# Kernel optimization log

Measured on AMD Instinct MI355X. Metric: run time of the kernel, lower is better.

The kernel has to match this reference:

```python
"""One inference step of a 1-layer hybrid streaming encoder (parallel head groups, Hymba-style).

Per layer: adaLN(c)-modulated RMSNorm -> ONE combined input projection whose columns are split between
  * forgetting-attention heads (FoX): q, k, v (8 heads x 64) and 8 per-head forget-gate logits
  * a short gated convolution group (LFM2 style): gates B, C and input u (512 channels = 8 groups x 64)
Each group's output is RMS-normalised, the two are concatenated and mapped by ONE output projection,
then an adaLN-gated residual add; then an adaLN-modulated squared-ReLU MLP; final adaLN RMSNorm.

Inputs:
  x_prompt (BATCH, SEQ, D_MODEL), x_sample (DEC_BATCH, DEC_SEQ, D_MODEL)
  cache_k, cache_v (DEPTH, DEC_BATCH, PAST_LEN, N_ATT_HEADS, HEAD_DIM)
  cache_logf       (DEPTH, DEC_BATCH, PAST_LEN, N_ATT_HEADS)   per-row log forget values
  cache_conv       (DEPTH, DEC_BATCH, CONV_WIDTH-1, CONV_DIM)  last conv input rows
  c_prompt (BATCH, D_MODEL), c_sample (DEC_BATCH, D_MODEL)      conditioning vectors
  weights (leading DEPTH axis for per-layer arrays)
Returns the tuple:
  (y_prompt (BATCH, SEQ, D_MODEL), y_sample (DEC_BATCH, DEC_SEQ, D_MODEL),
   new_k_prompt (DEPTH, BATCH, SEQ, H, HD), new_v_prompt (DEPTH, BATCH, SEQ, H, HD),
   new_logf_prompt (DEPTH, BATCH, SEQ, H), new_conv_prompt (DEPTH, BATCH, CONV_WIDTH-1, CONV_DIM),
   new_k_sample (DEPTH, DEC_BATCH, DEC_SEQ, H, HD), new_v_sample (DEPTH, DEC_BATCH, DEC_SEQ, H, HD),
   new_logf_sample (DEPTH, DEC_BATCH, DEC_SEQ, H), new_conv_sample (DEPTH, DEC_BATCH, CONV_WIDTH-1, CONV_DIM))
"""
import jax, jax.numpy as jnp
from jax import lax

D_MODEL = 1024
BATCH = 16
SEQ = 4096
DEPTH = 1
DEC_BATCH = 8
DEC_SEQ = 16
PAST_LEN = 4096

N_ATT_HEADS = 8
HEAD_DIM = 64
ATT_DIM = N_ATT_HEADS * HEAD_DIM
N_CONV_GROUPS = 8
CONV_DIM = N_CONV_GROUPS * HEAD_DIM
CONV_WIDTH = 3
D_FF = 4 * D_MODEL
Q_BLOCK = 128
NORM_EPS = 1e-6
PROJ_DIM = 3 * ATT_DIM + N_ATT_HEADS + 3 * CONV_DIM
ATT_SCALE = HEAD_DIM ** -0.5


def rmsnorm(x, g):
    xf = x.astype(jnp.float32)
    y = xf * lax.rsqrt(jnp.mean(xf * xf, axis=-1, keepdims=True) + NORM_EPS)
    return (y * g.astype(jnp.float32)).astype(x.dtype)


def modulate(h, shift, scale):
    return h * (1 + scale[:, None, :]) + shift[:, None, :]


def to_heads(t):
    return t.reshape(t.shape[:-1] + (N_ATT_HEADS, HEAD_DIM))


def mix_inputs(h, w_in, b_f):
    p = h @ w_in
    cuts = [ATT_DIM, 2 * ATT_DIM, 3 * ATT_DIM, 3 * ATT_DIM + N_ATT_HEADS,
            3 * ATT_DIM + N_ATT_HEADS + CONV_DIM, 3 * ATT_DIM + N_ATT_HEADS + 2 * CONV_DIM]
    q, k, v, fl, bg, cg, u = jnp.split(p, cuts, axis=-1)
    logf = jax.nn.log_sigmoid(fl.astype(jnp.float32) + b_f.astype(jnp.float32))
    return to_heads(q), to_heads(k), to_heads(v), logf, bg, cg * u


def fox_prompt(q, k, v, logf):
    B, S = q.shape[0], q.shape[1]
    nb = S // Q_BLOCK
    F = jnp.cumsum(logf, axis=1)
    Fk = F.transpose(0, 2, 1)[:, :, None, :]
    qb = q.reshape(B, nb, Q_BLOCK, N_ATT_HEADS, HEAD_DIM).transpose(1, 0, 2, 3, 4)
    Fqb = F.reshape(B, nb, Q_BLOCK, N_ATT_HEADS).transpose(1, 0, 3, 2)
    kpos = jnp.arange(S)

    def block(args):
        qi, fqi, bi = args
        s = jnp.einsum('bqhd,bkhd->bhqk', qi, k, preferred_element_type=jnp.float32) * ATT_SCALE
        s = s + fqi[..., None] - Fk
        qpos = bi * Q_BLOCK + jnp.arange(Q_BLOCK)
        s = jnp.where(kpos[None, :] <= qpos[:, None], s, -jnp.inf)
        p = jax.nn.softmax(s, axis=-1)
        return jnp.einsum('bhqk,bkhd->bqhd', p.astype(v.dtype), v)

    o = lax.map(block, (qb, Fqb, jnp.arange(nb)))
    return o.transpose(1, 0, 2, 3, 4).reshape(B, S, ATT_DIM)


def fox_sample(q, k, v, logf, ck, cv, clogf):
    B, T = q.shape[0], q.shape[1]
    P = ck.shape[1]
    k_all = jnp.concatenate([ck.astype(k.dtype), k], axis=1)
    v_all = jnp.concatenate([cv.astype(v.dtype), v], axis=1)
    F = jnp.cumsum(jnp.concatenate([clogf.astype(jnp.float32), logf], axis=1), axis=1)
    Fq = F[:, P:].transpose(0, 2, 1)[..., None]
    Fk = F.transpose(0, 2, 1)[:, :, None, :]
    s = jnp.einsum('bqhd,bkhd->bhqk', q, k_all, preferred_element_type=jnp.float32) * ATT_SCALE
    s = s + Fq - Fk
    mask = jnp.arange(P + T)[None, :] <= (P + jnp.arange(T))[:, None]
    s = jnp.where(mask, s, -jnp.inf)
    p = jax.nn.softmax(s, axis=-1)
    o = jnp.einsum('bhqk,bkhd->bqhd', p.astype(v_all.dtype), v_all)
    return o.reshape(B, T, ATT_DIM)


def short_conv(u, prev, w_conv):
    ue = jnp.concatenate([prev.astype(u.dtype), u], axis=1)
    y = lax.conv_general_dilated(ue, w_conv[:, None, :].astype(u.dtype), window_strides=(1,),
                                 padding='VALID', dimension_numbers=('NWC', 'WIO', 'NWC'),
                                 feature_group_count=CONV_DIM)
    return y, ue[:, -(CONV_WIDTH - 1):]


def run_layer(x, c, w_ada, b_ada, g1, g2, w_in, b_f, w_conv, g_att, g_conv, w_out, w_up, w_down,
              attend, conv_prev):
    sh1, sc1, gt1, sh2, sc2, gt2 = jnp.split(jax.nn.silu(c) @ w_ada + b_ada, 6, axis=-1)
    h = modulate(rmsnorm(x, g1), sh1, sc1)
    q, k, v, logf, bg, u = mix_inputs(h, w_in, b_f)
    att = attend(q, k, v, logf)
    cv, conv_state = short_conv(u, conv_prev, w_conv)
    merged = jnp.concatenate([rmsnorm(att, g_att), rmsnorm(bg * cv, g_conv)], axis=-1)
    x = x + gt1[:, None, :] * (merged @ w_out)
    h = modulate(rmsnorm(x, g2), sh2, sc2)
    x = x + gt2[:, None, :] * (jnp.square(jax.nn.relu(h @ w_up)) @ w_down)
    return x, k, v, logf, conv_state


def setup_inputs(seed: int = 0) -> dict:
    key = jax.random.key(seed)
    ks = jax.random.split(key, 24)

    def nrm(k, shape, scale=1.0):
        return jax.random.normal(k, shape, jnp.float32) * scale

    return {
        'x_prompt': nrm(ks[0], (BATCH, SEQ, D_MODEL)),
        'x_sample': nrm(ks[1], (DEC_BATCH, DEC_SEQ, D_MODEL)),
        'cache_k': nrm(ks[2], (DEPTH, DEC_BATCH, PAST_LEN, N_ATT_HEADS, HEAD_DIM)),
        'cache_v': nrm(ks[3], (DEPTH, DEC_BATCH, PAST_LEN, N_ATT_HEADS, HEAD_DIM)),
        'cache_logf': jax.nn.log_sigmoid(3.0 + nrm(ks[4], (DEPTH, DEC_BATCH, PAST_LEN, N_ATT_HEADS))),
        'cache_conv': nrm(ks[5], (DEPTH, DEC_BATCH, CONV_WIDTH - 1, CONV_DIM), 0.5),
        'c_prompt': nrm(ks[6], (BATCH, D_MODEL)),
        'c_sample': nrm(ks[7], (DEC_BATCH, D_MODEL)),
        'w_ada': nrm(ks[8], (DEPTH, D_MODEL, 6 * D_MODEL), 0.2 * D_MODEL ** -0.5),
        'b_ada': nrm(ks[9], (DEPTH, 6 * D_MODEL), 0.01),
        'g_norm1': 1.0 + nrm(ks[10], (DEPTH, D_MODEL), 0.05),
        'g_norm2': 1.0 + nrm(ks[11], (DEPTH, D_MODEL), 0.05),
        'w_in': nrm(ks[12], (DEPTH, D_MODEL, PROJ_DIM), D_MODEL ** -0.5),
        'b_f': 3.0 + nrm(ks[13], (DEPTH, N_ATT_HEADS), 0.5),
        'w_conv': nrm(ks[14], (DEPTH, CONV_WIDTH, CONV_DIM), CONV_WIDTH ** -0.5),
        'g_attn_out': 1.0 + nrm(ks[15], (DEPTH, ATT_DIM), 0.05),
        'g_conv_out': 1.0 + nrm(ks[16], (DEPTH, CONV_DIM), 0.05),
        'w_out': nrm(ks[17], (DEPTH, D_MODEL, D_MODEL), D_MODEL ** -0.5),
        'w_up': nrm(ks[18], (DEPTH, D_MODEL, D_FF), D_MODEL ** -0.5),
        'w_down': nrm(ks[19], (DEPTH, D_FF, D_MODEL), D_FF ** -0.5),
        'w_ada_final': nrm(ks[20], (D_MODEL, 2 * D_MODEL), 0.2 * D_MODEL ** -0.5),
        'b_ada_final': nrm(ks[21], (2 * D_MODEL,), 0.01),
        'g_final': 1.0 + nrm(ks[22], (D_MODEL,), 0.05),
    }


def reference(x_prompt, x_sample, cache_k, cache_v, cache_logf, cache_conv, c_prompt, c_sample,
              w_ada, b_ada, g_norm1, g_norm2, w_in, b_f, w_conv, g_attn_out, g_conv_out, w_out,
              w_up, w_down, w_ada_final, b_ada_final, g_final):
    xp, xs = x_prompt, x_sample
    kp, vp, lp, cp = [], [], [], []
    ksl, vsl, lsl, csl = [], [], [], []
    for l in range(DEPTH):
        lw = (w_ada[l], b_ada[l], g_norm1[l], g_norm2[l], w_in[l], b_f[l], w_conv[l],
              g_attn_out[l], g_conv_out[l], w_out[l], w_up[l], w_down[l])
        prev0 = jnp.zeros((xp.shape[0], CONV_WIDTH - 1, CONV_DIM), xp.dtype)
        xp, k1, v1, f1, s1 = run_layer(xp, c_prompt, *lw, fox_prompt, prev0)
        ck, cv, cf = cache_k[l], cache_v[l], cache_logf[l]
        attend_s = lambda q, k, v, f, ck=ck, cv=cv, cf=cf: fox_sample(q, k, v, f, ck, cv, cf)
        xs, k2, v2, f2, s2 = run_layer(xs, c_sample, *lw, attend_s, cache_conv[l])
        kp.append(k1); vp.append(v1); lp.append(f1); cp.append(s1)
        ksl.append(k2); vsl.append(v2); lsl.append(f2); csl.append(s2)

    def final(x, c):
        sh, sc = jnp.split(jax.nn.silu(c) @ w_ada_final + b_ada_final, 2, axis=-1)
        return modulate(rmsnorm(x, g_final), sh, sc)

    y_prompt = final(xp, c_prompt)
    y_sample = final(xs, c_sample)
    return (y_prompt, y_sample,
            jnp.stack(kp), jnp.stack(vp), jnp.stack(lp), jnp.stack(cp),
            jnp.stack(ksl), jnp.stack(vsl), jnp.stack(lsl), jnp.stack(csl))
```

## Files before the change

kernel.hip:

```cpp
#include <hip/hip_runtime.h>
#include <hip/hip_cooperative_groups.h>
#include <cstdio>
#include <cstdint>
#include <cmath>
namespace cg = cooperative_groups;

constexpr int MP = 65536;
constexpr int MS = 128;
constexpr int MPAD = 65792;
constexpr int DMODEL = 1024, FFD = 4096, NIN = 3072, PROJ = 3080;
constexpr float NORM_EPS = 1e-6f;
constexpr float LOG2E = 1.4426950408889634f;
constexpr float QSCALE = 0.125f * 1.4426950408889634f;
constexpr size_t O_YP = 0, O_YS = 67108864, O_KP = 67239936, O_VP = 100794368, O_LP = 134348800, O_CP = 134873088,
                 O_KS = 134889472, O_VS = 134955008, O_LS = 135020544, O_CS = 135021568;
constexpr size_t MiB = 1u << 20;
constexpr size_t WS_WIN = 0, WS_WOUT = 6 * MiB, WS_WUP = 8 * MiB, WS_WDN = 16 * MiB;
constexpr size_t WS_MOD = 24 * MiB, WS_MODF = 24 * MiB + 640 * 1024, WS_GM2 = 24 * MiB + 896 * 1024, WS_BU = 25 * MiB;
constexpr size_t WS_FS = 26 * MiB, WS_FSS = 28 * MiB, WS_PART = 30 * MiB, WS_SS = 32 * MiB;
constexpr size_t WS_R1 = 40 * MiB;
constexpr size_t R1_XN = WS_R1, R1_Q = WS_R1 + (size_t)MPAD * 2048;
constexpr size_t BUF512 = (size_t)MPAD * 512;
constexpr size_t WS_X1 = WS_R1 + 514 * MiB;
constexpr size_t WS_A2 = WS_X1 + 257 * MiB;
constexpr size_t WS_END = WS_A2 + 129 * MiB;
static_assert((size_t)MPAD * 8192 == 514 * MiB, "H size");

namespace pg8 {
#define PG8_LAS __attribute__((address_space(3)))
typedef unsigned short bf16_t;
typedef short bf16x8 __attribute__((ext_vector_type(8)));
typedef float f32x4 __attribute__((ext_vector_type(4)));
typedef unsigned u32x4 __attribute__((ext_vector_type(4)));
constexpr int BM = 256, BK = 64, HALF = 128, HTB = HALF * BK * 2  , STAGE_BYTES = 8 * HTB, NXCD = 8, WGM = 8;

__host__ __device__ __forceinline__ int lds_byte(int r, int c) { const int st = (r >> 4) * 2 + (c >> 5), rr = r & 15, cc = c & 31, ob = rr * 64 + cc * 2; return st * 1024 + (ob ^ (((ob >> 9) & 1) << 5)); }
__host__ __device__ __forceinline__ void stage_rc(int b, int& R, int& C) { const int st = b / 1024, sb = b % 1024, swz = sb ^ (((sb >> 9) & 1) << 5); R = (st >> 1) * 16 + swz / 64; C = (st & 1) * 32 + (swz % 64) / 2; }
__host__ __device__ __forceinline__ int perm32(int rho) { const int n = rho >> 4, i = rho & 15; return 8 * (i >> 2) + 4 * n + (i & 3); }

struct Unit { int pm, pn; };
struct Gemm { const bf16_t* A; const bf16_t* Bt; int M, N, K; };

struct StaticOrder {
    int nM, nN, nwg, G, c;
    __host__ __device__ void init(int M, int N, int G_, int c_) { nM = M / BM; nN = N / BM; nwg = nM * nN; G = G_; c = c_; }
    __host__ __device__ bool next(int i, Unit& u) const {
        const long L = (long)i * G + c; if (L >= nwg) return false;
        int wgid = (int)L; { const int q = nwg / NXCD, r = nwg % NXCD, xcd = wgid % NXCD, off = wgid / NXCD; wgid = (xcd < r ? xcd * (q + 1) : r * (q + 1) + (xcd - r) * q) + off; }
        const int nig = WGM * nN, gid = wgid / nig, fm = gid * WGM, gsz = (nM - fm) < WGM ? (nM - fm) : WGM;
        u.pm = fm + ((wgid % nig) % gsz); u.pn = (wgid % nig) / gsz; return true;
    }
// ... 94 lines not shown
                }
            }
    }
};
struct EpiDown {
    static constexpr bool PERM = true, AFTER_DRAIN = false;
    const float* mod; float* X1;
    __device__ __forceinline__ void operator()(const f32x4 (&acc)[2][2][4][2], const Unit& u, int wr, int wc, int fr, int fq) const {
        const int col0 = u.pn * BM + wc * 32 + 8 * fq;
        const int row0 = u.pm * BM + wr * 64 + fr;
#pragma unroll
        for (int ai = 0; ai < 2; ++ai) {
            if (u.pm == 256 && ai == 1) continue;
#pragma unroll
            for (int m = 0; m < 4; ++m) {
                const int row = row0 + ai * HALF + m * 16;
                const int mr = (u.pm < 256) ? (u.pm >> 4) : 16 + 4 * wr + m;
                const float* gt = mod + (size_t)mr * 6144 + 5120;
                float* xr = X1 + (size_t)row * 1024;
#pragma unroll
                for (int bj = 0; bj < 2; ++bj) {
                    const int c = col0 + bj * HALF;
                    const f32x4 xa = *(const f32x4*)(xr + c), xb = *(const f32x4*)(xr + c + 4);
                    const f32x4 ga = *(const f32x4*)(gt + c), gb = *(const f32x4*)(gt + c + 4);
                    *(f32x4*)(xr + c) = xa + ga * acc[ai][bj][m][0]; *(f32x4*)(xr + c + 4) = xb + gb * acc[ai][bj][m][1];
                }
            }
        }
    }
};

template <class Epi, class Sched, bool ALIGN_EPI = false, bool SP2 = false>
__device__ __forceinline__ void gemm_phase(PG8_LAS unsigned char* lds, const Gemm g, const Sched& S, const Epi& E) {
    const int tid = threadIdx.x, wid = __builtin_amdgcn_readfirstlane(tid >> 6), lane = tid & 63, wr = wid >> 2, wc = wid & 3, fr = lane & 15, fq = lane >> 4;
    const int K = g.K, nt = K / BK;
    unsigned voffA[2], voffB[2];
#pragma unroll
    for (int i = 0; i < 2; ++i) { int R, C; stage_rc(tid * 16 + i * 8192, R, C); const int Rb = Epi::PERM ? ((R & ~31) + perm32(R & 31)) : R;
        voffA[i] = (unsigned)(R * K + C) * 2u; voffB[i] = (unsigned)(Rb * K + C) * 2u; }
    const size_t kstep = (size_t)(BK * 2);
    const size_t hstep = (size_t)HALF * K * 2;
    const size_t tstep = 2 * hstep;
    const unsigned ldsw = (unsigned)wid * 1024u;
    const int aoff = lds_byte(wr * 64 + fr, fq * 8), boff = lds_byte(wc * 32 + fr, fq * 8);
#define PG8_SA(b, h) (((b) * 2 + (h)) * HTB)
#define PG8_SB(b, h) ((4 + (b) * 2 + (h)) * HTB)
#define PG8_STAGE(bufoff, gbase, voff) do { _Pragma("unroll") for (int _i = 0; _i < 2; ++_i) \
        __builtin_amdgcn_global_load_lds((const unsigned*)((const char*)(gbase) + (voff)[_i]), (PG8_LAS unsigned*)(lds + (bufoff) + ldsw + _i * 8192), 16, 0, 0); } while (0)
#define PG8_LDA(dst, b, h) do { _Pragma("unroll") for (int m = 0; m < 4; ++m) _Pragma("unroll") for (int k = 0; k < 2; ++k) dst[m][k] = *(const PG8_LAS bf16x8*)(lds + PG8_SA(b, h) + aoff + m * 2048 + k * 1024); } while (0)
#define PG8_LDB(dst, b, h) do { _Pragma("unroll") for (int n = 0; n < 2; ++n) _Pragma("unroll") for (int k = 0; k < 2; ++k) dst[n][k] = *(const PG8_LAS bf16x8*)(lds + PG8_SB(b, h) + boff + n * 2048 + k * 1024); } while (0)
#define PG8_MMA(ai, bj, At, Bt) do { __builtin_amdgcn_s_setprio(1); _Pragma("unroll") for (int m = 0; m < 4; ++m) _Pragma("unroll") for (int n = 0; n < 2; ++n) _Pragma("unroll") for (int k = 0; k < 2; ++k) \
        acc[ai][bj][m][n] = __builtin_amdgcn_mfma_f32_16x16x32_bf16(Bt[n][k], At[m][k], acc[ai][bj][m][n], 0, 0, 0); __builtin_amdgcn_s_setprio(0); } while (0)
#define PG8_WAIT_V(n) asm volatile("s_waitcnt vmcnt(" #n ")" ::: "memory")
#define PG8_WAIT_L(n) asm volatile("s_waitcnt lgkmcnt(" #n ")" ::: "memory")
#define PG8_BAR __builtin_amdgcn_s_barrier()
#define PG8_SCHED __builtin_amdgcn_sched_barrier(0)
    Unit cur, nxt; int ui = 0;
    if (!S.next(0, cur)) return;
    f32x4 acc[2][2][4][2];
#pragma unroll
    for (int a = 0; a < 2; ++a)
#pragma unroll
        for (int b = 0; b < 2; ++b)
#pragma unroll
            for (int m = 0; m < 4; ++m)
#pragma unroll
                for (int n = 0; n < 2; ++n) acc[a][b][m][n] = (f32x4){0.f, 0.f, 0.f, 0.f};
// ... 178 lines not shown
    for (int r = 4; r < 16; r += 4) { a = max3f(a, p0[r], p0[r + 1]); b = max3f(b, p0[r + 2], p0[r + 3]); a = max3f(a, p1[r], p1[r + 1]); b = max3f(b, p1[r + 2], p1[r + 3]); }
    const float m = fmaxf(a, b);
    auto rr = __builtin_amdgcn_permlane32_swap(__float_as_uint(m), __float_as_uint(m), false, false);
    return fmaxf(__uint_as_float(rr[0]), __uint_as_float(rr[1]));
}
#define ATT_WAIT_BAR0() asm volatile("s_waitcnt vmcnt(0) lgkmcnt(0)\n\ts_barrier" ::: "memory")
__device__ __forceinline__ void qkt(f32x16& p0, f32x16& p1, const LAS char* Kslot, const bf16x8* qr, const f32x16& cin, int r32, int hi) {
    const LAS char* kb = Kslot + hi * 1024 + r32 * 16;
#pragma unroll
    for (int d0 = 0; d0 < 4; ++d0) {
        const bf16x8 b0 = *(const LAS bf16x8*)(kb + d0 * 2048);
        const bf16x8 b1 = *(const LAS bf16x8*)(kb + d0 * 2048 + 512);
        if (d0 == 0) { p0 = __builtin_amdgcn_mfma_f32_32x32x16_bf16(b0, qr[0], cin, 0, 0, 0); p1 = __builtin_amdgcn_mfma_f32_32x32x16_bf16(b1, qr[0], cin, 0, 0, 0); }
        else { p0 = __builtin_amdgcn_mfma_f32_32x32x16_bf16(b0, qr[d0], p0, 0, 0, 0); p1 = __builtin_amdgcn_mfma_f32_32x32x16_bf16(b1, qr[d0], p1, 0, 0, 0); }
    }
}
__device__ __forceinline__ void pv(f32x16* o, int vb, bf16x8 pa0, bf16x8 pa1, bf16x8 pa2, bf16x8 pa3) {
#pragma unroll
    for (int d0 = 0; d0 < 2; ++d0) { s16x4 lo[4], hi[4];
#pragma unroll
        for (int ks = 0; ks < 4; ++ks) {
            asm volatile("ds_read_b64_tr_b16 %0,%1 offset:%c2" : "=&v"(lo[ks]) : "v"(vb), "i"(d0 * 4096 + ks * 1024) : "memory");
            asm volatile("ds_read_b64_tr_b16 %0,%1 offset:%c2" : "=&v"(hi[ks]) : "v"(vb), "i"(d0 * 4096 + ks * 1024 + 512) : "memory"); }
        asm volatile("s_waitcnt lgkmcnt(0)" ::: "memory"); __builtin_amdgcn_sched_barrier(0);
#define ATT_PK(k) (bf16x8){lo[k][0], lo[k][1], lo[k][2], lo[k][3], hi[k][0], hi[k][1], hi[k][2], hi[k][3]}
        o[d0] = __builtin_amdgcn_mfma_f32_32x32x16_bf16(pa0, ATT_PK(0), o[d0], 0, 0, 0);
        o[d0] = __builtin_amdgcn_mfma_f32_32x32x16_bf16(pa1, ATT_PK(1), o[d0], 0, 0, 0);
        o[d0] = __builtin_amdgcn_mfma_f32_32x32x16_bf16(pa2, ATT_PK(2), o[d0], 0, 0, 0);
        o[d0] = __builtin_amdgcn_mfma_f32_32x32x16_bf16(pa3, ATT_PK(3), o[d0], 0, 0, 0);
#undef ATT_PK
    }
}
__device__ __forceinline__ void attn_unit(int b, int h, int qb, const bf16* Q, const bf16* __restrict__ K, const bf16* __restrict__ V, bf16* O, const float* __restrict__ F2g, LAS char* shm) {
    const int tid = threadIdx.x, lane = tid & 63, r32 = lane & 31, hi = lane >> 5; const int wid = __builtin_amdgcn_readfirstlane(tid >> 6);
    const long rowbase = (long)b * SEQ; const int q0 = qb * QB;
    const bf16* Qw = Q + (rowbase + q0 + wid * QBLK) * DM + h * D;
    const bf16* Kh = K + rowbase * DM + h * D, *Vh = V + rowbase * DM + h * D;
    const unsigned lds0 = (unsigned)(uintptr_t)shm;
    LAS float* wsf = (LAS float*)(shm + LDS_WS) + wid * 64;
    LAS float* Fl = (LAS float*)(shm + LDS_F);
    const bf16* ksrc = Kh + (long)lane * DM + wid * 8;
    const bf16* vsrc = Vh + (long)(16 * (wid & 3) + (lane >> 2)) * DM + (wid >> 2) * 32 + (lane & 3) * 8;
    const unsigned kdst = lds0 + LDS_K + wid * 1024, vdst = lds0 + LDS_V + wid * 1024;
#define DMA_K(t, slot) glds16(ksrc + (long)(t) * KVBLK * DM, (unsigned)__builtin_amdgcn_readfirstlane(kdst + (slot)))
#define DMA_V(t, slot) glds16(vsrc + (long)(t) * KVBLK * DM, (unsigned)__builtin_amdgcn_readfirstlane(vdst + (slot)))
    const int vb0 = (int)(lds0 + LDS_V) + ((lane >> 4) & 1) * 32 + (lane & 3) * 8 + (4 * hi + ((lane & 15) >> 2)) * 64;
    const int NT = (q0 + QB) / KVBLK;
    DMA_K(0, 0); DMA_V(0, 0);
    for (int i = tid; i < NT * 64; i += NTHR) Fl[i] = F2g[i];
    bf16x8 qr[4];
#pragma unroll
    for (int d0 = 0; d0 < 4; ++d0) qr[d0] = *reinterpret_cast<const bf16x8*>(&Qw[(long)r32 * DM + d0 * 16 + hi * 8]);
    const float fqv = F2g[q0 + wid * QBLK + r32];
    f32x16 cin;
#pragma unroll
    for (int r = 0; r < 16; ++r) cin[r] = fqv;
    float mrun = -1e30f, l_reg = 0.f; f32x16 o[2];
#pragma unroll
    for (int r = 0; r < 16; ++r) { o[0][r] = 0.f; o[1][r] = 0.f; }
    const int qrel = wid * QBLK + r32;
    for (int t = 0; t < NT; ++t) {
        const int slot = (t & 1) * SLOTB;
        ATT_WAIT_BAR0();
        if (t + 1 < NT) { DMA_K(t + 1, slot ^ SLOTB); DMA_V(t + 1, slot ^ SLOTB); }
        const int jb = t - (NT - 4);
        if (jb >= 0 && 64 * jb > wid * QBLK + 31) continue;
        f32x16 p0, p1;
        qkt(p0, p1, (const LAS char*)(shm + LDS_K + slot), qr, cin, r32, hi);
#pragma unroll
        for (int g = 0; g < 4; ++g) {
            const f32x4 f0 = *(const LAS f32x4*)(Fl + 64 * t + 8 * g + 4 * hi), f1 = *(const LAS f32x4*)(Fl + 64 * t + 32 + 8 * g + 4 * hi);
#pragma unroll
            for (int j = 0; j < 4; ++j) { p0[4 * g + j] -= f0[j]; p1[4 * g + j] -= f1[j]; }
        }
        if (jb >= 0) cmask(p0, p1, jb, qrel, hi);
        const float rm = rowmax(p0, p1);
        const float mn = fmaxf(mrun, rm), alpha = __builtin_amdgcn_exp2f(mrun - mn); mrun = mn;
        float sacc = 0.f;
#pragma unroll
        for (int r = 0; r < 16; ++r) { p0[r] = __builtin_amdgcn_exp2f(p0[r] - mn); p1[r] = __builtin_amdgcn_exp2f(p1[r] - mn); sacc += p0[r] + p1[r]; }
        l_reg = l_reg * alpha + sacc;
        if (hi == 0) wsf[r32] = alpha;
        u32x4 pw0, pw1, pw2, pw3;
        pw0 = (u32x4){pk2(p0[0], p0[1]), pk2(p0[2], p0[3]), pk2(p0[4], p0[5]), pk2(p0[6], p0[7])};
        pw1 = (u32x4){pk2(p0[8], p0[9]), pk2(p0[10], p0[11]), pk2(p0[12], p0[13]), pk2(p0[14], p0[15])};
        pw2 = (u32x4){pk2(p1[0], p1[1]), pk2(p1[2], p1[3]), pk2(p1[4], p1[5]), pk2(p1[6], p1[7])};
        pw3 = (u32x4){pk2(p1[8], p1[9]), pk2(p1[10], p1[11]), pk2(p1[12], p1[13]), pk2(p1[14], p1[15])};
        LDS_WAIT();
#pragma unroll
        for (int r = 0; r < 16; ++r) { const float f = wsf[crow(r, hi)]; o[0][r] *= f; o[1][r] *= f; }
        pv(o, vb0 + slot, __builtin_bit_cast(bf16x8, pw0), __builtin_bit_cast(bf16x8, pw1), __builtin_bit_cast(bf16x8, pw2), __builtin_bit_cast(bf16x8, pw3));
    }
    { auto rr = __builtin_amdgcn_permlane32_swap(__float_as_uint(l_reg), __float_as_uint(l_reg), false, false); l_reg = __uint_as_float(rr[0]) + __uint_as_float(rr[1]); }
    if (hi == 0) wsf[32 + r32] = l_reg; LDS_WAIT();
    float rli[16];
#pragma unroll
    for (int r = 0; r < 16; ++r) rli[r] = __builtin_amdgcn_rcpf(wsf[32 + crow(r, hi)]);
    bf16* Ow = O + (rowbase + q0 + wid * QBLK) * DM + h * D;
    { LAS bf16* stg = (LAS bf16*)(shm + LDS_OST) + wid * 2048;
#pragma unroll
      for (int r = 0; r < 16; ++r) { const int orow = crow(r, hi);
#pragma unroll
        for (int d0 = 0; d0 < 2; ++d0) stg[orow * 64 + d0 * 32 + r32] = (bf16)f2bf(o[d0][r] * rli[r]); }
      LDS_WAIT();
#pragma unroll
      for (int i = 0; i < 4; ++i) { const int row = i * 8 + (lane >> 3), ch = lane & 7; const u32x4 v = *(const LAS u32x4*)(stg + row * 64 + ch * 8); *(u32x4*)(Ow + (long)row * DM + ch * 8) = v; } }
    asm volatile("s_waitcnt vmcnt(0) lgkmcnt(0)\n\ts_barrier" ::: "memory");
#undef DMA_K
#undef DMA_V
}
}

__device__ __forceinline__ void attn_sample_unit(int b, int h, int sp, const Args& a, LAS char* shm) {
    const int tid = threadIdx.x, lane = tid & 63; const int wid = __builtin_amdgcn_readfirstlane(tid >> 6);
    LAS float* qs = (LAS float*)shm;
    LAS float* ps = (LAS float*)(shm + 4096) + wid * 1024;
    LAS float* red = (LAS float*)(shm + 4096 + 32768);
    const bf16* Qb = (const bf16*)(a.ws + R1_Q) + (size_t)(MP + 16 * b) * 512 + h * 64;
    for (int i = tid; i < 1024; i += NTHR) qs[i] = bf2f(Qb[(i >> 6) * 512 + (i & 63)]);
    const float* F = (const float*)(a.ws + WS_FSS) + (size_t)(b * 8 + h) * 4112;
    __syncthreads();
    float m[16], ll[16], o[16];
#pragma unroll
// ... 49 lines not shown
#pragma unroll
        for (int w = 0; w < 8; ++w) M = fmaxf(M, red[(w * 16 + i) * 66 + 64]);
        float L = 0.f, O0 = 0.f, O1 = 0.f;
#pragma unroll
        for (int w = 0; w < 8; ++w) { const float f = __builtin_amdgcn_exp2f(red[(w * 16 + i) * 66 + 64] - M); L += red[(w * 16 + i) * 66 + 65] * f; O0 += red[(w * 16 + i) * 66 + dd] * f; O1 += red[(w * 16 + i) * 66 + dd + 32] * f; }
        float* pp = (float*)(a.ws + WS_PART) + ((size_t)((b * 8 + h) * 4 + sp) * 16 + i) * 66;
        pp[dd] = O0; pp[dd + 32] = O1; if (dd == 0) { pp[64] = M; pp[65] = L; }
    }
    __syncthreads();
}

__device__ __forceinline__ void scan_seq(int seq, const Args& a, LAS float* sm) {
    const int tid = threadIdx.x, lane = tid & 63, wid = tid >> 6;
    const bool smp = seq >= 128; const int s = smp ? seq - 128 : seq; const int b = s >> 3, h = s & 7;
    const float* src = smp ? a.in[I_CLF] + (size_t)(b * 4096) * 8 + h : a.out + O_LP + (size_t)(b * 4096) * 8 + h;
    float v[8]; float run = 0.f;
#pragma unroll
    for (int i = 0; i < 8; ++i) { run += src[(size_t)(tid * 8 + i) * 8]; v[i] = run; }
    float inc = run;
#pragma unroll
    for (int o = 1; o < 64; o <<= 1) { const float t = __shfl_up(inc, o); if (lane >= o) inc += t; }
    if (lane == 63) sm[wid] = inc;
    __syncthreads();
    float off = inc - run;
    for (int w = 0; w < wid; ++w) off += sm[w];
    float* dst = smp ? (float*)(a.ws + WS_FSS) + (size_t)s * 4112 : (float*)(a.ws + WS_FS) + (size_t)s * 4096;
#pragma unroll
    for (int i = 0; i < 8; ++i) dst[tid * 8 + i] = (off + v[i]) * LOG2E;
    if (smp && tid == NTHR - 1) {
        float r2 = off + v[7];
        for (int i = 0; i < 16; ++i) { r2 += a.out[O_LS + (size_t)(b * 16 + i) * 8 + h]; dst[4096 + i] = r2 * LOG2E; }
    }
    __syncthreads();
}

__global__ void __launch_bounds__(NTHR, 2) hymba_fwd(Args a) {
    extern __shared__ __attribute__((aligned(16))) unsigned char lds_raw[];
    LAS unsigned char* lds = (LAS unsigned char*)lds_raw;
    cg::grid_group grid = cg::this_grid();
    const int tid = threadIdx.x, lane = tid & 63; const int wave = __builtin_amdgcn_readfirstlane(tid >> 6);
    const int G = gridDim.x, bx = blockIdx.x;
    const int vcu = (G % 8 == 0) ? (bx % 8) * (G / 8) + bx / 8 : bx;
    const int gw = vcu * NWAVES + wave, NGW = G * NWAVES;
    unsigned char* ws = a.ws;
    float* mod = (float*)(ws + WS_MOD); float* modf = (float*)(ws + WS_MODF); float* gm2 = (float*)(ws + WS_GM2); float* BU = (float*)(ws + WS_BU);
    bf16* Win_t = (bf16*)(ws + WS_WIN); bf16* Wout_t = (bf16*)(ws + WS_WOUT); bf16* Wup_t = (bf16*)(ws + WS_WUP); bf16* Wdn_t = (bf16*)(ws + WS_WDN);
    bf16* XN = (bf16*)(ws + R1_XN); bf16* QB = (bf16*)(ws + R1_Q); bf16* Hb = (bf16*)(ws + WS_R1);
    float* X1 = (float*)(ws + WS_X1); bf16* A2 = (bf16*)(ws + WS_A2); float* SS = (float*)(ws + WS_SS);

    {
        LAS float* A = (LAS float*)lds; LAS float* red = (LAS float*)(lds + 98304);
        for (int i = tid; i < 24 * 1024; i += NTHR) { const int r = i >> 10, k = i & 1023; const float c = (r < 16) ? a.in[I_CP][r * 1024 + k] : a.in[I_CS][(r - 16) * 1024 + k]; A[i] = c / (1.f + __expf(-c)); }
        __syncthreads();
        for (int grp = bx; grp < 256; grp += G) {
            const int col = grp * 32;
            if (col < 6144) gemv24_group(A, red, a.in[I_WADA], 6144, col, a.in[I_BADA], mod, 6144, tid);
            else gemv24_group(A, red, a.in[I_WADAF], 2048, col - 6144, a.in[I_BADAF], modf, 2048, tid);
        }
        __syncthreads();
    }
    {
        LAS float* scr = (LAS float*)(lds + wave * 16384);
        constexpr int I_IN = 16 * 96, I_OUT = 16 * 32, I_UP = 16 * 128, I_DN = 64 * 32, NITEMS = I_IN + I_OUT + I_UP + I_DN;
        for (int it = gw; it < NITEMS; it += NGW) {
            int r = it;
            if (r < I_IN) { const int kb = r / 96, nb = r % 96; transpose_item(a.in[I_WIN], PROJ, 1024, Win_t, 64 * kb, 32 * nb + (nb >= 48 ? 8 : 0), 32 * nb, scr, lane); continue; } r -= I_IN;
            if (r < I_OUT) { const int kb = r / 32, nb = r % 32; transpose_item(a.in[I_WOUT], 1024, 1024, Wout_t, 64 * kb, 32 * nb, 32 * nb, scr, lane); continue; } r -= I_OUT;
            if (r < I_UP) { const int kb = r / 128, nb = r % 128; transpose_item(a.in[I_WUP], 4096, 1024, Wup_t, 64 * kb, 32 * nb, 32 * nb, scr, lane); continue; } r -= I_UP;
            { const int kb = r / 32, nb = r % 32; transpose_item(a.in[I_WDN], 1024, 4096, Wdn_t, 64 * kb, 32 * nb, 32 * nb, scr, lane); }
        }
    }
    grid.sync();
    {
        LAS float* WfT = (LAS float*)lds;
        for (int i = tid; i < 8192; i += NTHR) { const int hh = i & 7, k = i >> 3; WfT[hh * 1024 + k] = a.in[I_WIN][(size_t)k * PROJ + 1536 + hh]; }
        for (int i = bx * NTHR + tid; i < 24 * 1024; i += G * NTHR) { const int r = i >> 10, k = i & 1023; gm2[i] = a.in[I_G2][k] * (1.f + mod[(size_t)r * 6144 + 4096 + k]); }
        __syncthreads();
        f32x4 g1v[4];
#pragma unroll
        for (int j = 0; j < 4; ++j) g1v[j] = ((const f32x4*)a.in[I_G1])[lane + 64 * j];
// ... 5 lines not shown
                continue;
            }
            const float* xr = (row < MP) ? a.in[I_XP] + (size_t)row * 1024 : a.in[I_XS] + (size_t)(row - MP) * 1024;
            const int mr = (row < MP) ? (row >> 12) : 16 + ((row - MP) >> 4);
            const f32x4* x4 = (const f32x4*)xr + lane; const f32x4* sh4 = (const f32x4*)(mod + (size_t)mr * 6144) + lane; const f32x4* sc4 = (const f32x4*)(mod + (size_t)mr * 6144 + 1024) + lane;
            f32x4 v[4]; float ss = 0.f;
#pragma unroll
            for (int j = 0; j < 4; ++j) { v[j] = x4[64 * j]; ss += (v[j][0] * v[j][0] + v[j][1] * v[j][1]) + (v[j][2] * v[j][2] + v[j][3] * v[j][3]); }
            const float rstd = 1.0f / sqrtf(wave_sum(ss) * (1.0f / 1024.0f) + NORM_EPS);
            float fl[8];
#pragma unroll
            for (int hh = 0; hh < 8; ++hh) fl[hh] = 0.f;
#pragma unroll
            for (int j = 0; j < 4; ++j) {
                const f32x4 hv = (v[j] * rstd) * g1v[j] * (sc4[64 * j] + 1.0f) + sh4[64 * j];
                xo[64 * j] = (u32x2){pk2(hv[0], hv[1]), pk2(hv[2], hv[3])};
#pragma unroll
                for (int hh = 0; hh < 8; ++hh) { const f32x4 w = *(const LAS f32x4*)(WfT + hh * 1024 + 4 * lane + 256 * j); fl[hh] += (hv[0] * w[0] + hv[1] * w[1]) + (hv[2] * w[2] + hv[3] * w[3]); }
            }
            float z = 0.f;
#pragma unroll
            for (int hh = 0; hh < 8; ++hh) { const float t = wave_sum(fl[hh]); z = (lane == hh) ? t : z; }
            if (lane < 8) {
                z += a.in[I_BF][lane];
                const float lf = fminf(z, 0.f) - log1pf(__expf(-fabsf(z)));
                if (row < MP) a.out[O_LP + (size_t)row * 8 + lane] = lf; else a.out[O_LS + (size_t)(row - MP) * 8 + lane] = lf;
            }
        }
    }
    grid.sync();
    {
        for (int seq = bx; seq < 192; seq += G) scan_seq(seq, a, (LAS float*)lds);
        __syncthreads();
        pg8::Gemm g{XN, Win_t, MPAD, NIN, 1024}; pg8::StaticOrder S; S.init(MPAD, NIN, G, bx);
        pg8::EpiIn E{QB, a.out};
        pg8::gemm_phase<pg8::EpiIn, pg8::StaticOrder, true, true>(lds, g, S, E);
    }
    grid.sync();
    {
        const bf16* Qp = QB; const bf16* Kp = QB + BUF512; const bf16* Vp = QB + 2 * BUF512;
        for (int u = vcu; u < 256; u += G) attn_sample_unit(u >> 5, (u >> 2) & 7, u & 3, a, (LAS char*)lds);
        for (int u = vcu; u < 2048; u += G) {
            const int c = u & 255, i = u >> 8; const int bh = c >> 1, par = c & 1;
            const int k = 7 - i;
            const int qb = par ? ((k & 1) ? 4 * (k >> 1) + 2 : 4 * (k >> 1) + 1) : ((k & 1) ? 4 * (k >> 1) + 3 : 4 * (k >> 1));
            att::attn_unit(bh >> 3, bh & 7, qb, Qp, Kp, Vp, (bf16*)Qp, (const float*)(ws + WS_FS) + (size_t)bh * 4096, (LAS char*)lds);
        }
    }
    grid.sync();
    {
        {
            LAS float* A = (LAS float*)lds; LAS float* red = (LAS float*)(lds + 98304);
            if (bx < 128) {
                for (int i = tid; i < 24 * 1024; i += NTHR) { const int r = i >> 10, k = i & 1023; A[i] = mod[(size_t)r * 6144 + 3072 + k]; }
                __syncthreads();
                for (int grp = bx; grp < 128; grp += G) gemv24_group(A, red, a.in[I_WUP], 4096, grp * 32, nullptr, BU, 4096, tid);
            }
        }
        const bf16* Ob = QB; const bf16* BGb = QB + 3 * BUF512; const bf16* CGb = QB + 4 * BUF512; const bf16* Ub = QB + 5 * BUF512;
        bf16* MG = XN;
        const int c0 = 8 * lane;
        float gatt[8], gconv[8], w0[8], w1[8], w2[8];
#pragma unroll
        for (int j = 0; j < 8; ++j) { gatt[j] = a.in[I_GATT][c0 + j]; gconv[j] = a.in[I_GCONV][c0 + j]; w0[j] = a.in[I_WCONV][c0 + j]; w1[j] = a.in[I_WCONV][512 + c0 + j]; w2[j] = a.in[I_WCONV][1024 + c0 + j]; }
        for (int run = gw; run < 2048 + 8; run += NGW) {
            const bool smp = run >= 2048; const int bs = run - 2048;
            const int row0 = smp ? MP + bs * 16 : run * 32; const int nrows = smp ? 16 : 32;
            float um2[8], um1[8];
            if (smp) {
#pragma unroll
                for (int j = 0; j < 8; ++j) { um2[j] = a.in[I_CCONV][(size_t)(bs * 2) * 512 + c0 + j]; um1[j] = a.in[I_CCONV][(size_t)(bs * 2 + 1) * 512 + c0 + j]; }
            } else if ((row0 & 4095) == 0) {
#pragma unroll
                for (int j = 0; j < 8; ++j) { um2[j] = 0.f; um1[j] = 0.f; }
            } else {
                float ca[8], ua[8];
                unpack8(*(const u32x4*)(CGb + (size_t)(row0 - 2) * 512 + c0), ca); unpack8(*(const u32x4*)(Ub + (size_t)(row0 - 2) * 512 + c0), ua);
#pragma unroll
                for (int j = 0; j < 8; ++j) um2[j] = ca[j] * ua[j];
                unpack8(*(const u32x4*)(CGb + (size_t)(row0 - 1) * 512 + c0), ca); unpack8(*(const u32x4*)(Ub + (size_t)(row0 - 1) * 512 + c0), ua);
// ... 20 lines not shown
                    const float rl = 1.0f / L;
#pragma unroll
                    for (int j = 0; j < 8; ++j) at[j] *= rl;
                }
                float ss = 0.f;
#pragma unroll
                for (int j = 0; j < 8; ++j) ss += at[j] * at[j];
                const float ra = 1.0f / sqrtf(wave_sum(ss) * (1.0f / 512.0f) + NORM_EPS);
#pragma unroll
                for (int j = 0; j < 8; ++j) at[j] = at[j] * ra * gatt[j];
                *(u32x4*)(MG + (size_t)row * 1024 + c0) = pack8f(at);
                float bgv[8], ca[8], ua[8], u8[8], y[8];
                unpack8(*(const u32x4*)(BGb + (size_t)row * 512 + c0), bgv); unpack8(*(const u32x4*)(CGb + (size_t)row * 512 + c0), ca); unpack8(*(const u32x4*)(Ub + (size_t)row * 512 + c0), ua);
                float s2 = 0.f;
#pragma unroll
                for (int j = 0; j < 8; ++j) { u8[j] = ca[j] * ua[j]; y[j] = bgv[j] * (w0[j] * um2[j] + w1[j] * um1[j] + w2[j] * u8[j]); s2 += y[j] * y[j]; }
                const float rc = 1.0f / sqrtf(wave_sum(s2) * (1.0f / 512.0f) + NORM_EPS);
#pragma unroll
                for (int j = 0; j < 8; ++j) y[j] = y[j] * rc * gconv[j];
                *(u32x4*)(MG + (size_t)row * 1024 + 512 + c0) = pack8f(y);
                if (!smp) { const int t = row & 4095; if (t >= 4094) { float* co = a.out + O_CP + (size_t)((row >> 12) * 2 + (t - 4094)) * 512 + c0;
#pragma unroll
                        for (int j = 0; j < 8; ++j) co[j] = u8[j]; } }
                else if (rr >= 14) { float* co = a.out + O_CS + (size_t)(bs * 2 + (rr - 14)) * 512 + c0;
#pragma unroll
                        for (int j = 0; j < 8; ++j) co[j] = u8[j]; }
#pragma unroll
                for (int j = 0; j < 8; ++j) { um2[j] = um1[j]; um1[j] = u8[j]; }
            }
        }
    }
    grid.sync();
    {
        pg8::Gemm g{XN, Wout_t, MPAD, 1024, 1024}; pg8::StaticOrder S; S.init(MPAD, 1024, G, bx);
        pg8::EpiOut E{a.in[I_XP], a.in[I_XS], mod, gm2, X1, A2, SS};
        pg8::gemm_phase<pg8::EpiOut, pg8::StaticOrder, true, true>(lds, g, S, E);
    }
    grid.sync();
    {
        pg8::Gemm g{A2, Wup_t, MPAD, FFD, 1024}; pg8::StaticOrder S; S.init(MPAD, FFD, G, bx);
        pg8::EpiUp E{SS, BU, Hb};
        pg8::gemm_phase<pg8::EpiUp, pg8::StaticOrder, true, true>(lds, g, S, E);
    }
    grid.sync();
    {
        pg8::Gemm g{Hb, Wdn_t, MPAD, 1024, FFD}; pg8::StaticOrder S; S.init(MPAD, 1024, G, bx);
        pg8::EpiDown E{mod, X1};
        pg8::gemm_phase<pg8::EpiDown, pg8::StaticOrder, true, true>(lds, g, S, E);
    }
    grid.sync();
    {
        f32x4 gfv[4];
#pragma unroll
        for (int j = 0; j < 4; ++j) gfv[j] = ((const f32x4*)a.in[I_GF])[lane + 64 * j];
        for (int row = gw; row < MP + MS; row += NGW) {
            const int mr = (row < MP) ? (row >> 12) : 16 + ((row - MP) >> 4);
            const f32x4* x4 = (const f32x4*)(X1 + (size_t)row * 1024) + lane;
            const f32x4* sh4 = (const f32x4*)(modf + (size_t)mr * 2048) + lane; const f32x4* sc4 = (const f32x4*)(modf + (size_t)mr * 2048 + 1024) + lane;
            f32x4* yo = (f32x4*)((row < MP) ? a.out + O_YP + (size_t)row * 1024 : a.out + O_YS + (size_t)(row - MP) * 1024) + lane;
            f32x4 v[4]; float ss = 0.f;
#pragma unroll
            for (int j = 0; j < 4; ++j) { v[j] = x4[64 * j]; ss += (v[j][0] * v[j][0] + v[j][1] * v[j][1]) + (v[j][2] * v[j][2] + v[j][3] * v[j][3]); }
            const float rstd = 1.0f / sqrtf(wave_sum(ss) * (1.0f / 1024.0f) + NORM_EPS);
#pragma unroll
            for (int j = 0; j < 4; ++j) yo[64 * j] = (v[j] * rstd) * gfv[j] * (sc4[64 * j] + 1.0f) + sh4[64 * j];
        }
    }
}

extern "C" void kernel_launch(void* const* d_in, const int* in_sizes, int n_in, void* d_out, int out_size, void* d_ws, size_t ws_size, hipStream_t stream) {
    static int grid = 0;
    if (grid == 0) {
        if (n_in != 23 || ws_size < WS_END) { fprintf(stderr, "kernel_launch: expected 23 inputs and >= %zu bytes of workspace; got %d, %zu\n", (size_t)WS_END, n_in, ws_size); grid = -1; return; }
        int dev = 0, cus = 0, per_cu = 0;
        hipGetDevice(&dev); hipDeviceGetAttribute(&cus, hipDeviceAttributeMultiprocessorCount, dev);
        hipFuncSetAttribute((const void*)hymba_fwd, hipFuncAttributeMaxDynamicSharedMemorySize, LDS_BYTES);
        hipOccupancyMaxActiveBlocksPerMultiprocessor(&per_cu, (const void*)hymba_fwd, NTHR, LDS_BYTES);
        if (per_cu < 1) { fprintf(stderr, "kernel_launch: occupancy query says %d blocks per CU\n", per_cu); per_cu = 1; }
        if (per_cu > 1) per_cu = 1;
// ... 12 lines not shown
```

Measured before the change: 3.128 ms.

## Split sample rows into thin MFMA GEMMs and add lazy softmax rescaling

The 128 decode-sample rows are no longer padded into the big 256-row-tiled GEMMs. Each of the four GEMM phases now handles them with a separate thin 16-row MFMA path, with fused epilogues and split-K atomics for the down projection, so the large GEMMs run over exactly the prompt rows. The attention inner loop switches to a lazy online-softmax that only rescales the output accumulator when some row max rises above a threshold, skipping the exp and multiply work otherwise. It also adds asm barriers on tid and an NO_ATT debug guard. The risks are bf16 overflow headroom in the lazy rescale, atomic nondeterminism in the sample down projection, and the thin-path imbalance across CUs.

```diff
diff --git a/kernel.hip b/kernel.hip
--- a/kernel.hip
+++ b/kernel.hip
@@ -17,6 +17,7 @@
 constexpr size_t MiB = 1u << 20;
 constexpr size_t WS_WIN = 0, WS_WOUT = 6 * MiB, WS_WUP = 8 * MiB, WS_WDN = 16 * MiB;
 constexpr size_t WS_MOD = 24 * MiB, WS_MODF = 24 * MiB + 640 * 1024, WS_GM2 = 24 * MiB + 896 * 1024, WS_BU = 25 * MiB;
+constexpr size_t WS_SST = 25 * MiB + 512 * 1024;
 constexpr size_t WS_FS = 26 * MiB, WS_FSS = 28 * MiB, WS_PART = 30 * MiB, WS_SS = 32 * MiB;
 constexpr size_t WS_R1 = 40 * MiB;
 constexpr size_t R1_XN = WS_R1, R1_Q = WS_R1 + (size_t)MPAD * 2048;
@@ -177,7 +178,8 @@
 
 template <class Epi, class Sched, bool ALIGN_EPI = false, bool SP2 = false>
 __device__ __forceinline__ void gemm_phase(PG8_LAS unsigned char* lds, const Gemm g, const Sched& S, const Epi& E) {
-    const int tid = threadIdx.x, wid = __builtin_amdgcn_readfirstlane(tid >> 6), lane = tid & 63, wr = wid >> 2, wc = wid & 3, fr = lane & 15, fq = lane >> 4;
+    int tid_ = threadIdx.x; asm volatile("" : "+v"(tid_));
+    const int tid = tid_, wid = __builtin_amdgcn_readfirstlane(tid >> 6), lane = tid & 63, wr = wid >> 2, wc = wid & 3, fr = lane & 15, fq = lane >> 4;
     const int K = g.K, nt = K / BK;
     unsigned voffA[2], voffB[2];
 #pragma unroll
@@ -422,7 +424,8 @@
     }
 }
 __device__ __forceinline__ void attn_unit(int b, int h, int qb, const bf16* Q, const bf16* __restrict__ K, const bf16* __restrict__ V, bf16* O, const float* __restrict__ F2g, LAS char* shm) {
-    const int tid = threadIdx.x, lane = tid & 63, r32 = lane & 31, hi = lane >> 5; const int wid = __builtin_amdgcn_readfirstlane(tid >> 6);
+    int tid_ = threadIdx.x; asm volatile("" : "+v"(tid_));
+    const int tid = tid_, lane = tid & 63, r32 = lane & 31, hi = lane >> 5; const int wid = __builtin_amdgcn_readfirstlane(tid >> 6);
     const long rowbase = (long)b * SEQ; const int q0 = qb * QB;
     const bf16* Qw = Q + (rowbase + q0 + wid * QBLK) * DM + h * D;
     const bf16* Kh = K + rowbase * DM + h * D, *Vh = V + rowbase * DM + h * D;
@@ -445,7 +448,7 @@
     f32x16 cin;
 #pragma unroll
     for (int r = 0; r < 16; ++r) cin[r] = fqv;
-    float mrun = -1e30f, l_reg = 0.f; f32x16 o[2];
+    float mref = 0.f, l_reg = 0.f; f32x16 o[2];
 #pragma unroll
     for (int r = 0; r < 16; ++r) { o[0][r] = 0.f; o[1][r] = 0.f; }
     const int qrel = wid * QBLK + r32;
@@ -465,20 +468,30 @@
         }
         if (jb >= 0) cmask(p0, p1, jb, qrel, hi);
         const float rm = rowmax(p0, p1);
-        const float mn = fmaxf(mrun, rm), alpha = __builtin_amdgcn_exp2f(mrun - mn); mrun = mn;
+        bool resc = false;
+        if (t == 0 || __any(rm > 8.0f)) {
+            const float dl = (t == 0) ? rm : fmaxf(rm, 0.f);
+            mref += dl;
+#pragma unroll
+            for (int r = 0; r < 16; ++r) { p0[r] -= dl; p1[r] -= dl; }
+#pragma unroll
+            for (int r = 0; r < 16; ++r) cin[r] = fqv - mref;
+            if (t != 0) { const float f = __builtin_amdgcn_exp2f(-dl); l_reg *= f; if (hi == 0) wsf[r32] = f; resc = true; }
+        }
         float sacc = 0.f;
 #pragma unroll
-        for (int r = 0; r < 16; ++r) { p0[r] = __builtin_amdgcn_exp2f(p0[r] - mn); p1[r] = __builtin_amdgcn_exp2f(p1[r] - mn); sacc += p0[r] + p1[r]; }
-        l_reg = l_reg * alpha + sacc;
-        if (hi == 0) wsf[r32] = alpha;
+        for (int r = 0; r < 16; ++r) { p0[r] = __builtin_amdgcn_exp2f(p0[r]); p1[r] = __builtin_amdgcn_exp2f(p1[r]); sacc += p0[r] + p1[r]; }
+        l_reg += sacc;
         u32x4 pw0, pw1, pw2, pw3;
         pw0 = (u32x4){pk2(p0[0], p0[1]), pk2(p0[2], p0[3]), pk2(p0[4], p0[5]), pk2(p0[6], p0[7])};
         pw1 = (u32x4){pk2(p0[8], p0[9]), pk2(p0[10], p0[11]), pk2(p0[12], p0[13]), pk2(p0[14], p0[15])};
         pw2 = (u32x4){pk2(p1[0], p1[1]), pk2(p1[2], p1[3]), pk2(p1[4], p1[5]), pk2(p1[6], p1[7])};
         pw3 = (u32x4){pk2(p1[8], p1[9]), pk2(p1[10], p1[11]), pk2(p1[12], p1[13]), pk2(p1[14], p1[15])};
-        LDS_WAIT();
-#pragma unroll
-        for (int r = 0; r < 16; ++r) { const float f = wsf[crow(r, hi)]; o[0][r] *= f; o[1][r] *= f; }
+        if (resc) {
+            LDS_WAIT();
+#pragma unroll
+            for (int r = 0; r < 16; ++r) { const float f = wsf[crow(r, hi)]; o[0][r] *= f; o[1][r] *= f; }
+        }
         pv(o, vb0 + slot, __builtin_bit_cast(bf16x8, pw0), __builtin_bit_cast(bf16x8, pw1), __builtin_bit_cast(bf16x8, pw2), __builtin_bit_cast(bf16x8, pw3));
     }
     { auto rr = __builtin_amdgcn_permlane32_swap(__float_as_uint(l_reg), __float_as_uint(l_reg), false, false); l_reg = __uint_as_float(rr[0]) + __uint_as_float(rr[1]); }
@@ -594,6 +607,20 @@
         for (int i = 0; i < 16; ++i) { r2 += a.out[O_LS + (size_t)(b * 16 + i) * 8 + h]; dst[4096 + i] = r2 * LOG2E; }
     }
     __syncthreads();
+}
+
+__device__ __forceinline__ f32x4 thin_gemm(const bf16* A, int lda, const bf16* Bt, int ldb, int kbeg, int klen, int n0, int wave, int lane) {
+    const int fr = lane & 15, fq = lane >> 4;
+    const bf16* ap = A + (size_t)(16 * wave + fr) * lda + kbeg + 8 * fq;
+    const bf16* bp = Bt + (size_t)(n0 + fr) * ldb + kbeg + 8 * fq;
+    f32x4 acc0 = {0.f, 0.f, 0.f, 0.f}, acc1 = {0.f, 0.f, 0.f, 0.f};
+#pragma unroll 4
+    for (int k = 0; k < klen; k += 64) {
+        const bf16x8 a0 = *(const bf16x8*)(ap + k), b0 = *(const bf16x8*)(bp + k), a1 = *(const bf16x8*)(ap + k + 32), b1 = *(const bf16x8*)(bp + k + 32);
+        acc0 = __builtin_amdgcn_mfma_f32_16x16x32_bf16(b0, a0, acc0, 0, 0, 0);
+        acc1 = __builtin_amdgcn_mfma_f32_16x16x32_bf16(b1, a1, acc1, 0, 0, 0);
+    }
+    return acc0 + acc1;
 }
 
 __global__ void __launch_bounds__(NTHR, 2) hymba_fwd(Args a) {
@@ -608,6 +635,7 @@
     float* mod = (float*)(ws + WS_MOD); float* modf = (float*)(ws + WS_MODF); float* gm2 = (float*)(ws + WS_GM2); float* BU = (float*)(ws + WS_BU);
     bf16* Win_t = (bf16*)(ws + WS_WIN); bf16* Wout_t = (bf16*)(ws + WS_WOUT); bf16* Wup_t = (bf16*)(ws + WS_WUP); bf16* Wdn_t = (bf16*)(ws + WS_WDN);
     bf16* XN = (bf16*)(ws + R1_XN); bf16* QB = (bf16*)(ws + R1_Q); bf16* Hb = (bf16*)(ws + WS_R1);
+    float* SST = (float*)(ws + WS_SST);
     float* X1 = (float*)(ws + WS_X1); bf16* A2 = (bf16*)(ws + WS_A2); float* SS = (float*)(ws + WS_SS);
 
     {
@@ -679,7 +707,16 @@
     {
         for (int seq = bx; seq < 192; seq += G) scan_seq(seq, a, (LAS float*)lds);
         __syncthreads();
-        pg8::Gemm g{XN, Win_t, MPAD, NIN, 1024}; pg8::StaticOrder S; S.init(MPAD, NIN, G, bx);
+        for (int slab = vcu; slab < NIN / 16; slab += G) {
+            const int n0 = slab * 16, fr = lane & 15, fq = lane >> 4;
+            const f32x4 acc = thin_gemm(XN + (size_t)MP * 1024, 1024, Win_t, 1024, 0, 1024, n0, wave, lane);
+            const int c = n0 + 4 * fq, t = c >> 9, cc = c & 511, row = 16 * wave + fr;
+            const f32x4 v = acc * ((t == 0) ? QSCALE : 1.f);
+            *(u32x2*)(QB + (size_t)t * BUF512 + (size_t)(MP + row) * 512 + cc) = (u32x2){pk2(v[0], v[1]), pk2(v[2], v[3])};
+            if (t == 1) *(f32x4*)(a.out + O_KS + (size_t)row * 512 + cc) = v;
+            if (t == 2) *(f32x4*)(a.out + O_VS + (size_t)row * 512 + cc) = v;
+        }
+        pg8::Gemm g{XN, Win_t, MP, NIN, 1024}; pg8::StaticOrder S; S.init(MP, NIN, G, bx);
         pg8::EpiIn E{QB, a.out};
         pg8::gemm_phase<pg8::EpiIn, pg8::StaticOrder, true, true>(lds, g, S, E);
     }
@@ -687,12 +724,14 @@
     {
         const bf16* Qp = QB; const bf16* Kp = QB + BUF512; const bf16* Vp = QB + 2 * BUF512;
         for (int u = vcu; u < 256; u += G) attn_sample_unit(u >> 5, (u >> 2) & 7, u & 3, a, (LAS char*)lds);
+#ifndef NO_ATT
         for (int u = vcu; u < 2048; u += G) {
             const int c = u & 255, i = u >> 8; const int bh = c >> 1, par = c & 1;
             const int k = 7 - i;
             const int qb = par ? ((k & 1) ? 4 * (k >> 1) + 2 : 4 * (k >> 1) + 1) : ((k & 1) ? 4 * (k >> 1) + 3 : 4 * (k >> 1));
             att::attn_unit(bh >> 3, bh & 7, qb, Qp, Kp, Vp, (bf16*)Qp, (const float*)(ws + WS_FS) + (size_t)bh * 4096, (LAS char*)lds);
         }
+#endif
     }
     grid.sync();
     {
@@ -779,19 +818,56 @@
     }
     grid.sync();
     {
-        pg8::Gemm g{XN, Wout_t, MPAD, 1024, 1024}; pg8::StaticOrder S; S.init(MPAD, 1024, G, bx);
+        for (int slab = vcu; slab < 64; slab += G) {
+            const int n0 = slab * 16, fr = lane & 15, fq = lane >> 4;
+            const f32x4 acc = thin_gemm(XN + (size_t)MP * 1024, 1024, Wout_t, 1024, 0, 1024, n0, wave, lane);
+            const int c = n0 + 4 * fq, row = 16 * wave + fr, mr = 16 + wave;
+            const f32x4 xv = *(const f32x4*)(a.in[I_XS] + (size_t)row * 1024 + c), gt = *(const f32x4*)(mod + (size_t)mr * 6144 + 2048 + c), gm = *(const f32x4*)(gm2 + (size_t)mr * 1024 + c);
+            const f32x4 r0 = xv + gt * acc;
+            *(f32x4*)(X1 + (size_t)(MP + row) * 1024 + c) = r0;
+            const f32x4 am = r0 * gm;
+            *(u32x2*)(A2 + (size_t)(MP + row) * 1024 + c) = (u32x2){pk2(am[0], am[1]), pk2(am[2], am[3])};
+            float s = (r0[0] * r0[0] + r0[1] * r0[1]) + (r0[2] * r0[2] + r0[3] * r0[3]);
+            s += __shfl_xor(s, 16); s += __shfl_xor(s, 32);
+            if (fq == 0) SST[row * 64 + slab] = s;
+        }
+        pg8::Gemm g{XN, Wout_t, MP, 1024, 1024}; pg8::StaticOrder S; S.init(MP, 1024, G, bx);
         pg8::EpiOut E{a.in[I_XP], a.in[I_XS], mod, gm2, X1, A2, SS};
         pg8::gemm_phase<pg8::EpiOut, pg8::StaticOrder, true, true>(lds, g, S, E);
     }
     grid.sync();
     {
-        pg8::Gemm g{A2, Wup_t, MPAD, FFD, 1024}; pg8::StaticOrder S; S.init(MPAD, FFD, G, bx);
+        for (int slab = vcu; slab < 256; slab += G) {
+            const int n0 = slab * 16, fr = lane & 15, fq = lane >> 4;
+            const int row = 16 * wave + fr, mr = 16 + wave;
+            const f32x4* sp = (const f32x4*)(SST + row * 64 + 16 * fq);
+            const f32x4 s4 = (sp[0] + sp[1]) + (sp[2] + sp[3]);
+            float s = (s4[0] + s4[1]) + (s4[2] + s4[3]);
+            s += __shfl_xor(s, 16); s += __shfl_xor(s, 32);
+            const float rstd = 1.0f / sqrtf(s * (1.0f / 1024.0f) + NORM_EPS);
+            const f32x4 acc = thin_gemm(A2 + (size_t)MP * 1024, 1024, Wup_t, 1024, 0, 1024, n0, wave, lane);
+            const int c = n0 + 4 * fq;
+            f32x4 v = acc * rstd + *(const f32x4*)(BU + (size_t)mr * 4096 + c);
+#pragma unroll
+            for (int j = 0; j < 4; ++j) { const float q = fmaxf(v[j], 0.f); v[j] = q * q; }
+            *(u32x2*)(Hb + (size_t)(MP + row) * 4096 + c) = (u32x2){pk2(v[0], v[1]), pk2(v[2], v[3])};
+        }
+        pg8::Gemm g{A2, Wup_t, MP, FFD, 1024}; pg8::StaticOrder S; S.init(MP, FFD, G, bx);
         pg8::EpiUp E{SS, BU, Hb};
         pg8::gemm_phase<pg8::EpiUp, pg8::StaticOrder, true, true>(lds, g, S, E);
     }
     grid.sync();
     {
-        pg8::Gemm g{Hb, Wdn_t, MPAD, 1024, FFD}; pg8::StaticOrder S; S.init(MPAD, 1024, G, bx);
+        for (int slab = vcu; slab < 256; slab += G) {
+            const int n0 = (slab & 63) * 16, ks = slab >> 6, fr = lane & 15, fq = lane >> 4;
+            const f32x4 acc = thin_gemm(Hb + (size_t)MP * 4096, 4096, Wdn_t, 4096, ks * 1024, 1024, n0, wave, lane);
+            const int c = n0 + 4 * fq, row = 16 * wave + fr, mr = 16 + wave;
+            const f32x4 gt = *(const f32x4*)(mod + (size_t)mr * 6144 + 5120 + c);
+            float* xo = X1 + (size_t)(MP + row) * 1024 + c;
+#pragma unroll
+            for (int j = 0; j < 4; ++j) atomicAdd(xo + j, gt[j] * acc[j]);
+        }
+        pg8::Gemm g{Hb, Wdn_t, MP, 1024, FFD}; pg8::StaticOrder S; S.init(MP, 1024, G, bx);
         pg8::EpiDown E{mod, X1};
         pg8::gemm_phase<pg8::EpiDown, pg8::StaticOrder, true, true>(lds, g, S, E);
     }
```

Result: faster. 2.977 ms (-4.8%).
